# Kernel optimization log

Measured on AMD Instinct MI355X. Metric: run time of the kernel, lower is better.

Reference implementation:

```python
"""Hybrid bidirectional encoder layer: parallel head groups (Fourier mixing + 2-D neighbourhood attention)
sharing one combined input projection and one output projection, followed by a gated MLP with a
centred depthwise convolution over positions. Every sub-layer is modulated adaLN-style by a
per-sequence conditioning vector c. A single final RMSNorm closes the trunk.

Inputs:  x (BATCH, SEQ, D_MODEL) float32, c (BATCH, D_MODEL) float32, plus per-layer parameters
         stacked on a leading DEPTH axis.
Output:  (BATCH, SEQ, D_MODEL)
"""
import math
import jax, jax.numpy as jnp
from jax import lax

D_MODEL = 1024
BATCH = 8
SEQ = 2048
DEPTH = 1

GRID_W = 64
MIX_WIDTH = D_MODEL
FOURIER_WIDTH = MIX_WIDTH // 2
N_FOURIER_GROUPS = 4
FG_DIM = FOURIER_WIDTH // N_FOURIER_GROUPS
NA_WIDTH = MIX_WIDTH - FOURIER_WIDTH
HEAD_DIM = 64
NA_HEADS = NA_WIDTH // HEAD_DIM
WIN_R_MAX = 8
WIN_C = 16
IN_COLS = FOURIER_WIDTH + 3 * NA_WIDTH
D_FF = 2816
CONV_W = 3
N_MOD = 6
EPS = 1e-6
NEG_INF = -1e30


def rms_norm(x, g):
    xf = x.astype(jnp.float32)
    y = xf * lax.rsqrt(jnp.mean(xf * xf, axis=-1, keepdims=True) + EPS)
    return (y * g.astype(jnp.float32)).astype(x.dtype)


def modulate(h, shift, scale):
    return h * (1.0 + scale[:, None, :]) + shift[:, None, :]


def fourier_mix(u, w_four):
    B, S, _ = u.shape
    ug = u.reshape(B, S, N_FOURIER_GROUPS, FG_DIM).astype(jnp.float32)
    f = jnp.fft.fft2(ug, axes=(1, 3), norm="ortho").real.astype(u.dtype)
    y = jnp.einsum("bsgc,gcd->bsgd", f, w_four)
    return y.reshape(B, S, FOURIER_WIDTH)


def neighbourhood_attention(q, k, v, rpb):
    B, S, _ = q.shape
    rows = S // GRID_W
    kr = min(WIN_R_MAX, rows)

    def to_grid(t):
        return t.reshape(B, rows, GRID_W, NA_HEADS, HEAD_DIM).transpose(0, 3, 1, 2, 4)

    qg, kg, vg = to_grid(q), to_grid(k), to_grid(v)

    r = jnp.arange(rows)
    row_start = jnp.clip(r - kr // 2, 0, rows - kr)
    row_idx = row_start[:, None] + jnp.arange(kr)
    kb = jnp.take(kg, row_idx, axis=2)
    vb = jnp.take(vg, row_idx, axis=2)

    cols = jnp.arange(GRID_W)
    col_start = jnp.clip(cols - WIN_C // 2, 0, GRID_W - WIN_C)
    valid = (cols[None, :] >= col_start[:, None]) & (cols[None, :] < col_start[:, None] + WIN_C)

    dr = row_idx - r[:, None]
    dc = jnp.clip(cols[None, :] - cols[:, None], -(WIN_C - 1), WIN_C - 1)
    bias = rpb.astype(jnp.float32)[:, dr + (WIN_R_MAX - 1)]
    bias = bias[..., dc + (WIN_C - 1)]
    bias = jnp.where(valid, bias, NEG_INF).transpose(0, 1, 3, 2, 4)

    scale = 1.0 / math.sqrt(HEAD_DIM)
    s = jnp.einsum("bhrqd,bhrikd->bhrqik", qg, kb).astype(jnp.float32) * scale + bias[None]
    p = jax.nn.softmax(s.reshape(s.shape[:4] + (kr * GRID_W,)), axis=-1)
    p = p.reshape(s.shape).astype(v.dtype)
    o = jnp.einsum("bhrqik,bhrikd->bhrqd", p, vb)
    return o.transpose(0, 2, 3, 1, 4).reshape(B, S, NA_WIDTH)


def dwconv_centred(u, w, b):
    up = jnp.pad(u, ((0, 0), (1, 1), (0, 0)))
    return up[:, :-2] * w[0] + up[:, 1:-1] * w[1] + up[:, 2:] * w[2] + b


def setup_inputs(seed: int = 0) -> dict:
    key = jax.random.key(seed)
    ks = jax.random.split(key, 20)
    L, D = DEPTH, D_MODEL
    nrm = jax.random.normal
    return {
        "x": nrm(ks[0], (BATCH, SEQ, D), jnp.float32),
        "c": nrm(ks[1], (BATCH, D), jnp.float32),
        "w_ada": nrm(ks[2], (L, D, N_MOD * D), jnp.float32) * (0.5 * D ** -0.5),
        "b_ada": nrm(ks[3], (L, N_MOD * D), jnp.float32) * 0.02,
        "g_mix": 1.0 + 0.02 * nrm(ks[4], (L, D), jnp.float32),
        "w_in": nrm(ks[5], (L, D, IN_COLS), jnp.float32) * D ** -0.5,
        "w_four": nrm(ks[6], (L, N_FOURIER_GROUPS, FG_DIM, FG_DIM), jnp.float32) * FG_DIM ** -0.5,
        "rpb": nrm(ks[7], (L, NA_HEADS, 2 * WIN_R_MAX - 1, 2 * WIN_C - 1), jnp.float32) * 0.1,
        "g_four_out": 1.0 + 0.02 * nrm(ks[8], (L, FOURIER_WIDTH), jnp.float32),
        "g_na_out": 1.0 + 0.02 * nrm(ks[9], (L, NA_WIDTH), jnp.float32),
        "w_out": nrm(ks[10], (L, MIX_WIDTH, D), jnp.float32) * MIX_WIDTH ** -0.5,
        "g_ffn": 1.0 + 0.02 * nrm(ks[11], (L, D), jnp.float32),
        "w_up": nrm(ks[12], (L, D, 2 * D_FF), jnp.float32) * D ** -0.5,
        "conv_w": nrm(ks[13], (L, CONV_W, 2 * D_FF), jnp.float32) * CONV_W ** -0.5,
        "conv_b": nrm(ks[14], (L, 2 * D_FF), jnp.float32) * 0.02,
        "w_down": nrm(ks[15], (L, D_FF, D), jnp.float32) * D_FF ** -0.5,
        "g_final": 1.0 + 0.02 * nrm(ks[16], (D,), jnp.float32),
    }


def reference(x, c, w_ada, b_ada, g_mix, w_in, w_four, rpb, g_four_out, g_na_out, w_out,
              g_ffn, w_up, conv_w, conv_b, w_down, g_final):
    D = D_MODEL
    cs = jax.nn.silu(c)
    for l in range(DEPTH):
        mod = cs @ w_ada[l] + b_ada[l]
        sh1, sc1, gt1, sh2, sc2, gt2 = [mod[:, i * D:(i + 1) * D] for i in range(N_MOD)]

        h = modulate(rms_norm(x, g_mix[l]), sh1, sc1)
        proj = h @ w_in[l]
        u_f = proj[..., :FOURIER_WIDTH]
        q = proj[..., FOURIER_WIDTH:FOURIER_WIDTH + NA_WIDTH]
        k = proj[..., FOURIER_WIDTH + NA_WIDTH:FOURIER_WIDTH + 2 * NA_WIDTH]
        v = proj[..., FOURIER_WIDTH + 2 * NA_WIDTH:]
        y_f = rms_norm(fourier_mix(u_f, w_four[l]), g_four_out[l])
        y_na = rms_norm(neighbourhood_attention(q, k, v, rpb[l]), g_na_out[l])
        y = jnp.concatenate([y_f, y_na], axis=-1) @ w_out[l]
        x = x + gt1[:, None, :] * y

        h2 = modulate(rms_norm(x, g_ffn[l]), sh2, sc2)
        up = dwconv_centred(h2 @ w_up[l], conv_w[l], conv_b[l])
        a = jax.nn.silu(up[..., :D_FF]) * up[..., D_FF:]
        x = x + gt2[:, None, :] * (a @ w_down[l])
    return rms_norm(x, g_final)
```

## Files before the change

### kernel.hip

```cpp
#include <hip/hip_runtime.h>
#include <hip/hip_cooperative_groups.h>
#include <cstdio>
namespace cg = cooperative_groups;

#ifndef REPEAT_MASK
#define REPEAT_MASK 0
#endif
#ifndef MK_PER_PHASE
#define MK_PER_PHASE 0
#endif

#define LAS __attribute__((address_space(3)))
typedef unsigned short bf16_t;
typedef short bf16x8 __attribute__((ext_vector_type(8)));
typedef float f32x4 __attribute__((ext_vector_type(4)));
typedef float f32x2 __attribute__((ext_vector_type(2)));
typedef unsigned u32x4 __attribute__((ext_vector_type(4)));
typedef unsigned u32x2 __attribute__((ext_vector_type(2)));

constexpr int DM = 1024, NBATCH = 8, SEQ = 2048, NTOK = NBATCH * SEQ, DFF = 2816, NMOD = 6 * DM;
constexpr float EPS = 1e-6f;
constexpr int NTHREADS = 512, NWAVES = 8;
constexpr int LDS_STAGE = 131072, LDS_EXTRA = 20480, LDS_BYTES = LDS_STAGE + LDS_EXTRA;

constexpr size_t MiB = 1u << 20;
constexpr size_t WS_MOD = 0;
constexpr size_t WS_BAR = 512 * 1024;
constexpr size_t WS_SSQ1 = 1 * MiB;
constexpr size_t WS_SSQ2 = 2 * MiB;
constexpr size_t WS_WQK = 3 * MiB;
constexpr size_t WS_WA = 5 * MiB;
constexpr size_t WS_WOUT = 8 * MiB;
constexpr size_t WS_WUP = 10 * MiB;
constexpr size_t WS_WDN = 21 * MiB;
constexpr size_t WS_CS = 27 * MiB;
constexpr size_t WS_H = 47 * MiB;
constexpr size_t WS_VT = 79 * MiB;
constexpr size_t WS_QK = 95 * MiB;
constexpr size_t WS_VTA = 127 * MiB;
constexpr size_t WS_PQ = 31 * MiB;
constexpr size_t WS_YCAT = 178 * MiB;
constexpr size_t WS_A = 79 * MiB;
constexpr size_t WS_SIDE = 167 * MiB;
constexpr size_t WS_HE = 143 * MiB;
constexpr size_t WS_HO = 159 * MiB;
constexpr size_t WS_X1B = 210 * MiB;
constexpr size_t WS_END = 242 * MiB;

struct Params {
    const float *x, *c, *w_ada, *b_ada, *g_mix, *w_in, *w_four, *rpb, *g_four_out, *g_na_out, *w_out, *g_ffn, *w_up, *conv_w, *conv_b, *w_down, *g_final;
    float* out; unsigned char* ws;
    int ph_lo, ph_hi;
};

__device__ __forceinline__ unsigned cvt_pk_bf16(float lo, float hi) { unsigned r; asm volatile("v_cvt_pk_bf16_f32 %0, %1, %2" : "=v"(r) : "v"(lo), "v"(hi)); return r; }
__device__ __forceinline__ float bf_lo(unsigned w) { return __uint_as_float(w << 16); }
__device__ __forceinline__ float bf_hi(unsigned w) { return __uint_as_float(w & 0xffff0000u); }
__device__ __forceinline__ float wave_sum(float v) {
#pragma unroll
    for (int o = 1; o < 64; o <<= 1) v += __shfl_xor(v, o);
    return v;
}
__device__ __forceinline__ float silu_f(float v) { return v * __builtin_amdgcn_rcpf(1.0f + __expf(-v)); }
template <int CTRL> __device__ __forceinline__ float dpp_f(float v) {
    return __builtin_bit_cast(float, __builtin_amdgcn_mov_dpp(__builtin_bit_cast(int, v), CTRL, 0xF, 0xF, true));
}

#define XB_TMO      128
#define XB_XCNT(j)  (256  + 64 * (j))
#define XB_XSUB(j)  (1280 + 64 * (j))
#define XB_XGEN(j)  (2304 + 64 * (j))
#define XB_TOP      3328
#define XB_TOPGEN   3392
#define XCD_BAR_WORDS 3456
#define XB_SPIN_CAP (1u << 20)
__device__ __forceinline__ unsigned xb_ld(unsigned* p)              { return __hip_atomic_load(p, __ATOMIC_RELAXED, __HIP_MEMORY_SCOPE_AGENT); }
__device__ __forceinline__ unsigned xb_add(unsigned* p, unsigned v) { return __hip_atomic_fetch_add(p, v, __ATOMIC_RELAXED, __HIP_MEMORY_SCOPE_AGENT); }
__device__ __forceinline__ unsigned xb_xcc_id() { return (unsigned)__builtin_amdgcn_s_getreg((3 << 11) | 20) & 0xFu; }
#define XB_SPIN(cond, bar) do { unsigned _sp = 0; while (cond) { __builtin_amdgcn_s_sleep(1); \
    if ((++_sp & 255u) == 0u) { if (xb_ld(&(bar)[XB_TMO])) break; if (_sp > XB_SPIN_CAP) { atomicAdd(&(bar)[XB_TMO], 1u); break; } } } } while (0)
struct XcdBarrier { unsigned* bar; unsigned x; volatile LAS unsigned* st; unsigned G; };
__device__ __forceinline__ XcdBarrier xcd_barrier_post(unsigned* bar, volatile LAS unsigned* st, unsigned G) {
    XcdBarrier b; b.bar = bar; b.x = xb_xcc_id(); b.st = st; b.G = G;
    if (threadIdx.x == 0) (void)xb_add(&bar[XB_XCNT(b.x)], 1u);
    return b;
}
__device__ __forceinline__ void xcd_barrier_complete(unsigned* bar, unsigned x, unsigned& nloc, unsigned& nx, const unsigned G) {
    unsigned sum, cnt, mine, sp = 0u;
    for (;;) {
        sum = 0u; cnt = 0u; mine = 0u;
#pragma unroll
        for (unsigned j = 0; j < 16; ++j) { const unsigned c = xb_ld(&bar[XB_XCNT(j)]); sum += c; cnt += (c > 0u) ? 1u : 0u; mine = (j == x) ? c : mine; }
        if (sum == G) break;
        __builtin_amdgcn_s_sleep(1);
        if ((++sp & 255u) == 0u) { if (xb_ld(&bar[XB_TMO])) break; if (sp > XB_SPIN_CAP) { atomicAdd(&bar[XB_TMO], 1u); break; } }
    }
    nloc = mine > 0u ? mine : 1u; nx = cnt > 0u ? cnt : 1u;
}
__device__ __forceinline__ void xcd_barrier(const XcdBarrier& b) {
    asm volatile("s_waitcnt vmcnt(0)" ::: "memory");
    __syncthreads();
    if (threadIdx.x == 0) {
        unsigned* bar = b.bar;
        __builtin_amdgcn_s_waitcnt(0);
        unsigned nloc = b.st[0], nx = b.st[1];
        if (nloc == 0u) { xcd_barrier_complete(bar, b.x, nloc, nx, b.G); b.st[0] = nloc; b.st[1] = nx; }
        const unsigned old = xb_add(&bar[XB_XSUB(b.x)], 1u);
        const unsigned gen = old / nloc;
        if (old + 1u == (gen + 1u) * nloc) {
            __builtin_amdgcn_fence(__ATOMIC_RELEASE, "agent");
            asm volatile("s_waitcnt vmcnt(0)" ::: "memory");
            const unsigned og = xb_add(&bar[XB_TOP], 1u);
            const unsigned tg = og / nx;
            if (og + 1u == (tg + 1u) * nx) xb_add(&bar[XB_TOPGEN], 1u);
            else XB_SPIN(xb_ld(&bar[XB_TOPGEN]) == tg, bar);
            __builtin_amdgcn_fence(__ATOMIC_ACQUIRE, "agent");
            xb_add(&bar[XB_XGEN(b.x)], 1u);
            asm volatile("s_waitcnt vmcnt(0)" ::: "memory");
        } else {
            XB_SPIN(xb_ld(&bar[XB_XGEN(b.x)]) == gen, bar);
            __builtin_amdgcn_fence(__ATOMIC_ACQUIRE, "agent");
            asm volatile("s_waitcnt vmcnt(0)" ::: "memory");
        }
    }
    __syncthreads();
}

__device__ __forceinline__ void group_barrier(unsigned* ctr, unsigned& gen, unsigned nmemb) {
    asm volatile("s_waitcnt vmcnt(0)" ::: "memory");
    __syncthreads();
    ++gen;
    if (threadIdx.x == 0) {
        __builtin_amdgcn_fence(__ATOMIC_RELEASE, "agent");
        asm volatile("s_waitcnt vmcnt(0)" ::: "memory");
        (void)xb_add(ctr, 1u);
        const unsigned target = gen * nmemb; unsigned sp = 0;
        while (xb_ld(ctr) < target) { __builtin_amdgcn_s_sleep(1); if (++sp > (1u << 22)) break; }
        __builtin_amdgcn_fence(__ATOMIC_ACQUIRE, "agent");
        asm volatile("s_waitcnt vmcnt(0)" ::: "memory");
    }
    __syncthreads();
}

namespace pg8 {
constexpr int BM = 256, BK = 64, HALF = 128, HTB = HALF * BK * 2, NXCD = 8, WGM = 8;
__device__ __forceinline__ int lds_byte(int r, int c) { const int st = (r >> 4) * 2 + (c >> 5), rr = r & 15, cc = c & 31, ob = rr * 64 + cc * 2; return st * 1024 + (ob ^ (((ob >> 9) & 1) << 5)); }
__device__ __forceinline__ void stage_rc(int b, int& R, int& C) { const int st = b / 1024, sb = b % 1024, swz = sb ^ (((sb >> 9) & 1) << 5); R = (st >> 1) * 16 + swz / 64; C = (st & 1) * 32 + (swz % 64) / 2; }
__device__ __forceinline__ int perm32(int rho) { const int n = rho >> 4, i = rho & 15; return 8 * (i >> 2) + 4 * n + (i & 3); }

struct Unit { const char* pa; const char* pb; char* po; float* sp; int rp, RS, CS; int pm, pn; };

__device__ __forceinline__ void tile_map(int wgid, int nM, int nN, int& pm, int& pn) {
    const int nwg = nM * nN;
    { const int q = nwg / NXCD, r = nwg % NXCD, xcd = wgid % NXCD, off = wgid / NXCD; wgid = (xcd < r ? xcd * (q + 1) : r * (q + 1) + (xcd - r) * q) + off; }
    const int nig = WGM * nN, gid = wgid / nig, fm = gid * WGM, gsz = (nM - fm) < WGM ? (nM - fm) : WGM;
    pm = fm + ((wgid % nig) % gsz); pn = (wgid % nig) / gsz;
}

template <class Epi, class Sched>
__device__ __forceinline__ void gemm_phase(LAS unsigned char* lds, const int K, const Sched& S, const Epi& E) {
    const int tid = threadIdx.x, wid = __builtin_amdgcn_readfirstlane(tid >> 6), lane = tid & 63, wr = wid >> 2, wc = wid & 3, fr = lane & 15, fq = lane >> 4;
    const int nt = K / BK;
    unsigned voffA[2], voffB[2];
#pragma unroll
    for (int i = 0; i < 2; ++i) { int R, C; stage_rc(tid * 16 + i * 8192, R, C); const int Rb = Epi::PERM ? ((R & ~31) + perm32(R & 31)) : R;
        voffA[i] = (unsigned)(R * K + C) * 2u; voffB[i] = (unsigned)(Rb * K + C) * 2u; }
    const size_t kstep = (size_t)(BK * 2);
    const size_t hstep = (size_t)HALF * K * 2;
    const unsigned ldsw = (unsigned)wid * 1024u;
    const int aoff = lds_byte(wr * 64 + fr, fq * 8), boff = lds_byte(wc * 32 + fr, fq * 8);
#define PG8_SA(b, h) (((b) * 2 + (h)) * HTB)
#define PG8_SB(b, h) ((4 + (b) * 2 + (h)) * HTB)
#define PG8_STAGE(bufoff, gbase, voff) do { _Pragma("unroll") for (int _i = 0; _i < 2; ++_i) \
        __builtin_amdgcn_global_load_lds((const unsigned*)((const char*)(gbase) + (voff)[_i]), (LAS unsigned*)(lds + (bufoff) + ldsw + _i * 8192), 16, 0, 0); } while (0)
#define PG8_LDA(dst, b, h) do { _Pragma("unroll") for (int m = 0; m < 4; ++m) _Pragma("unroll") for (int k = 0; k < 2; ++k) dst[m][k] = *(const LAS bf16x8*)(lds + PG8_SA(b, h) + aoff + m * 2048 + k * 1024); } while (0)
#define PG8_LDB(dst, b, h) do { _Pragma("unroll") for (int n = 0; n < 2; ++n) _Pragma("unroll") for (int k = 0; k < 2; ++k) dst[n][k] = *(const LAS bf16x8*)(lds + PG8_SB(b, h) + boff + n * 2048 + k * 1024); } while (0)
#define PG8_MMA(ai, bj, At, Bt) do { __builtin_amdgcn_s_setprio(1); _Pragma("unroll") for (int m = 0; m < 4; ++m) _Pragma("unroll") for (int n = 0; n < 2; ++n) _Pragma("unroll") for (int k = 0; k < 2; ++k) \
        acc[ai][bj][m][n] = __builtin_amdgcn_mfma_f32_16x16x32_bf16(Bt[n][k], At[m][k], acc[ai][bj][m][n], 0, 0, 0); __builtin_amdgcn_s_setprio(0); } while (0)
#define PG8_WAIT_V(n) asm volatile("s_waitcnt vmcnt(" #n ")" ::: "memory")
#define PG8_WAIT_L(n) asm volatile("s_waitcnt lgkmcnt(" #n ")" ::: "memory")
#define PG8_BAR __builtin_amdgcn_s_barrier()
#define PG8_SCHED __builtin_amdgcn_sched_barrier(0)
    Unit cur, nxt; int ui = 0;
    if (!S.next(0, cur)) return;
    f32x4 acc[2][2][4][2];
#pragma unroll
    for (int a = 0; a < 2; ++a)
#pragma unroll
        for (int b = 0; b < 2; ++b)
#pragma unroll
            for (int m = 0; m < 4; ++m)
#pragma unroll
                for (int n = 0; n < 2; ++n) acc[a][b][m][n] = (f32x4){0.f, 0.f, 0.f, 0.f};
    bf16x8 At[4][2], B0[2][2], B1[2][2];
    const char* cA = cur.pa; const char* cB = cur.pb;
    PG8_STAGE(PG8_SB(0, 0), cB, voffB); PG8_STAGE(PG8_SA(0, 0), cA, voffA); PG8_STAGE(PG8_SB(0, 1), cB + hstep, voffB); PG8_STAGE(PG8_SA(0, 1), cA + hstep, voffA);
    if (wr == 1) PG8_BAR;
    PG8_WAIT_V(4); PG8_BAR;
    PG8_STAGE(PG8_SB(1, 0), cB + kstep, voffB); PG8_STAGE(PG8_SA(1, 0), cA + kstep, voffA); PG8_STAGE(PG8_SB(1, 1), cB + hstep + kstep, voffB);
    PG8_WAIT_V(6); PG8_BAR;
    for (;;) {
        const bool has_next = S.next(ui + 1, nxt);
        const char* nA = has_next ? nxt.pa : cA; const char* nB = has_next ? nxt.pb : cB;
        for (int t = 0; t < nt; t += 2) {
            const bool last = (t == nt - 2);
            const char* a1 = cA + (size_t)(t + 1) * kstep;
            const char* a2 = last ? nA : cA + (size_t)(t + 2) * kstep; const char* b2 = last ? nB : cB + (size_t)(t + 2) * kstep;
            const char* a3 = a2 + kstep; const char* b3 = b2 + kstep;
            PG8_LDB(B0, 0, 0); PG8_SCHED; PG8_LDA(At, 0, 0); PG8_STAGE(PG8_SA(1, 1), a1 + hstep, voffA);
            PG8_WAIT_L(8); PG8_BAR; PG8_WAIT_L(0); PG8_MMA(0, 0, At, B0); PG8_BAR; PG8_SCHED;
            PG8_LDB(B1, 0, 1); PG8_STAGE(PG8_SB(0, 0), b2, voffB);
            PG8_BAR; PG8_WAIT_L(0); PG8_MMA(0, 1, At, B1); PG8_BAR;
            PG8_LDA(At, 0, 1); PG8_STAGE(PG8_SA(0, 0), a2, voffA);
            PG8_BAR; PG8_WAIT_L(0); PG8_MMA(1, 0, At, B0); PG8_BAR; PG8_SCHED;
            PG8_STAGE(PG8_SB(0, 1), b2 + hstep, voffB);
            PG8_WAIT_V(6); PG8_BAR; PG8_MMA(1, 1, At, B1); PG8_BAR;
            PG8_LDB(B0, 1, 0); PG8_SCHED; PG8_LDA(At, 1, 0); PG8_STAGE(PG8_SA(0, 1), a2 + hstep, voffA);
            PG8_WAIT_L(8); PG8_BAR; PG8_WAIT_L(0); PG8_MMA(0, 0, At, B0); PG8_BAR; PG8_SCHED;
            PG8_LDB(B1, 1, 1); PG8_STAGE(PG8_SB(1, 0), b3, voffB);
            PG8_BAR; PG8_WAIT_L(0); PG8_MMA(0, 1, At, B1); PG8_BAR;
            PG8_LDA(At, 1, 1); PG8_STAGE(PG8_SA(1, 0), a3, voffA);
            PG8_BAR; PG8_WAIT_L(0); PG8_MMA(1, 0, At, B0); PG8_BAR; PG8_SCHED;
            PG8_STAGE(PG8_SB(1, 1), b3 + hstep, voffB);
            PG8_WAIT_V(6); PG8_BAR; PG8_MMA(1, 1, At, B1); PG8_BAR;
        }
        if constexpr (!Epi::AFTER_DRAIN) E(acc, cur, wr, wc, fr, fq);
        if (!has_next) break;
#pragma unroll
        for (int a = 0; a < 2; ++a)
#pragma unroll
            for (int b = 0; b < 2; ++b)
#pragma unroll
                for (int m = 0; m < 4; ++m)
#pragma unroll
                    for (int n = 0; n < 2; ++n) acc[a][b][m][n] = (f32x4){0.f, 0.f, 0.f, 0.f};
        cur = nxt; cA = nA; cB = nB; ++ui;
    }
    PG8_WAIT_V(0);
    if (wr == 0) PG8_BAR;
    PG8_BAR;
    if constexpr (Epi::AFTER_DRAIN) E.fused(acc, cur, wr, wc, fr, fq, lds, wid, lane);
#undef PG8_SA
#undef PG8_SB
#undef PG8_STAGE
#undef PG8_LDA
#undef PG8_LDB
#undef PG8_MMA
#undef PG8_WAIT_V
#undef PG8_WAIT_L
#undef PG8_BAR
#undef PG8_SCHED
}

struct EpiTileBf16 {
    static constexpr bool PERM = true, AFTER_DRAIN = false;
    __device__ __forceinline__ void operator()(const f32x4 (&acc)[2][2][4][2], const Unit& u, int wr, int wc, int fr, int fq) const {
        bf16_t* base = (bf16_t*)u.po + (size_t)wr * u.RS + (size_t)fr * u.rp + (size_t)(wc >> 1) * u.CS + (wc & 1) * 32 + 8 * fq;
#pragma unroll
        for (int ai = 0; ai < 2; ++ai)
#pragma unroll
            for (int m = 0; m < 4; ++m) { bf16_t* rowp = base + (size_t)(2 * ai) * u.RS + (size_t)(m * 16) * u.rp;
#pragma unroll
                for (int bj = 0; bj < 2; ++bj) { const f32x4 v0 = acc[ai][bj][m][0], v1 = acc[ai][bj][m][1];
                    u32x4 w; w.x = cvt_pk_bf16(v0[0], v0[1]); w.y = cvt_pk_bf16(v0[2], v0[3]); w.z = cvt_pk_bf16(v1[0], v1[1]); w.w = cvt_pk_bf16(v1[2], v1[3]);
                    *(u32x4*)(rowp + (size_t)(2 * bj) * u.CS) = w; } }
        if (u.sp) {
#pragma unroll
            for (int ai = 0; ai < 2; ++ai)
#pragma unroll
                for (int m = 0; m < 4; ++m) { float s = 0.f;
#pragma unroll
                    for (int bj = 0; bj < 2; ++bj)
#pragma unroll
                        for (int n = 0; n < 2; ++n) { const f32x4 v = acc[ai][bj][m][n]; s += (v[0] - v[1]) + (v[2] - v[3]); }
                    s += __shfl_xor(s, 16); s += __shfl_xor(s, 32);
                    if (fq == 0) u.sp[(size_t)(ai * HALF + wr * 64 + m * 16 + fr) * 32 + wc] = s; }
        }
    }
};
struct EpiResid {
    static constexpr bool PERM = false, AFTER_DRAIN = false;
    const float* base; float* out; const float* gate; float* ssq;
    __device__ __forceinline__ void operator()(const f32x4 (&acc)[2][2][4][2], const Unit& u, int wr, int wc, int fr, int fq) const {
        const int row0 = u.pm * BM + wr * 64 + fr, col0 = u.pn * BM + wc * 32 + 4 * fq, b = u.pm >> 3;
        f32x4 gv[2][2];
#pragma unroll
        for (int bj = 0; bj < 2; ++bj)
#pragma unroll
            for (int n = 0; n < 2; ++n) gv[bj][n] = *(const f32x4*)(gate + (size_t)b * NMOD + col0 + bj * HALF + n * 16);
#pragma unroll
        for (int ai = 0; ai < 2; ++ai)
#pragma unroll
            for (int m = 0; m < 4; ++m) { const int row = row0 + ai * HALF + m * 16; const size_t off = (size_t)row * DM + col0; float s = 0.f;
#pragma unroll
                for (int bj = 0; bj < 2; ++bj)
#pragma unroll
                    for (int n = 0; n < 2; ++n) { const f32x4 xv = *(const f32x4*)(base + off + bj * HALF + n * 16); const f32x4 o = xv + gv[bj][n] * acc[ai][bj][m][n];
                        *(f32x4*)(out + off + bj * HALF + n * 16) = o; s += (o[0] * o[0] + o[1] * o[1]) + (o[2] * o[2] + o[3] * o[3]); }
                s += __shfl_xor(s, 16); s += __shfl_xor(s, 32);
                if (fq == 0) ssq[(size_t)row * 16 + u.pn * 4 + wc] = s; }
    }
};
struct EpiUp {
    static constexpr bool PERM = true, AFTER_DRAIN = false;
    bf16_t* A; bf16_t* side; const float* cw; const float* cb;
    __device__ __forceinline__ void operator()(f32x4 (&acc)[2][2][4][2], const Unit& u, int wr, int wc, int fr, int fq) const {
        const int J0 = u.pn * 128 + wc * 32 + fq * 8;
        if (fr < 2 || fr >= 14) {
            const int slot = fr < 2 ? fr : fr - 12;
#pragma unroll
            for (int ai = 0; ai < 2; ++ai) { const int chunk = u.pm * 4 + ai * 2 + wr;
#pragma unroll
                for (int bj = 0; bj < 2; ++bj) { const f32x4 a0 = fr < 2 ? acc[ai][bj][0][0] : acc[ai][bj][3][0], a1 = fr < 2 ? acc[ai][bj][0][1] : acc[ai][bj][3][1];
                    u32x4 w; w.x = cvt_pk_bf16(a0[0], a0[1]); w.y = cvt_pk_bf16(a0[2], a0[3]); w.z = cvt_pk_bf16(a1[0], a1[1]); w.w = cvt_pk_bf16(a1[2], a1[3]);
                    *(u32x4*)(side + (size_t)(chunk * 4 + slot) * (2 * DFF) + bj * DFF + J0) = w; } }
        }
        const bool f0 = (fr == 0), f15 = (fr == 15);
#pragma unroll
        for (int bj = 0; bj < 2; ++bj)
#pragma unroll
            for (int n = 0; n < 2; ++n) {
                const int col = bj * DFF + J0 + n * 4;
                const f32x4 k0 = *(const f32x4*)(cw + col), k1 = *(const f32x4*)(cw + 2 * DFF + col), k2 = *(const f32x4*)(cw + 4 * DFF + col), kb = *(const f32x4*)(cb + col);
#pragma unroll
                for (int ai = 0; ai < 2; ++ai) {
                    const f32x4 c0 = acc[ai][bj][0][n], c1 = acc[ai][bj][1][n], c2 = acc[ai][bj][2][n], c3 = acc[ai][bj][3][n];
                    f32x4 o0, o1, o2, o3;
#pragma unroll
                    for (int j = 0; j < 4; ++j) {
                        const float r0 = dpp_f<0x121>(c0[j]), r1 = dpp_f<0x121>(c1[j]), r2 = dpp_f<0x121>(c2[j]), r3 = dpp_f<0x121>(c3[j]);
                        const float l0 = dpp_f<0x12F>(c0[j]), l1 = dpp_f<0x12F>(c1[j]), l2 = dpp_f<0x12F>(c2[j]), l3 = dpp_f<0x12F>(c3[j]);
                        o0[j] = k0[j] * r0 + k1[j] * c0[j] + k2[j] * (f15 ? l1 : l0) + kb[j];
                        o1[j] = k0[j] * (f0 ? r0 : r1) + k1[j] * c1[j] + k2[j] * (f15 ? l2 : l1) + kb[j];
                        o2[j] = k0[j] * (f0 ? r1 : r2) + k1[j] * c2[j] + k2[j] * (f15 ? l3 : l2) + kb[j];
                        o3[j] = k0[j] * (f0 ? r2 : r3) + k1[j] * c3[j] + k2[j] * l3 + kb[j];
                    }
                    asm volatile("" : "+v"(o0), "+v"(o1), "+v"(o2), "+v"(o3));
                    acc[ai][bj][0][n] = o0; acc[ai][bj][1][n] = o1; acc[ai][bj][2][n] = o2; acc[ai][bj][3][n] = o3;
                }
            }
#pragma unroll
        for (int ai = 0; ai < 2; ++ai) { const int chunk = u.pm * 4 + ai * 2 + wr;
#pragma unroll
            for (int m = 0; m < 4; ++m) {
                const f32x4 g0 = acc[ai][0][m][0], g1 = acc[ai][0][m][1], v0 = acc[ai][1][m][0], v1 = acc[ai][1][m][1];
                u32x4 w; w.x = cvt_pk_bf16(silu_f(g0[0]) * v0[0], silu_f(g0[1]) * v0[1]); w.y = cvt_pk_bf16(silu_f(g0[2]) * v0[2], silu_f(g0[3]) * v0[3]);
                w.z = cvt_pk_bf16(silu_f(g1[0]) * v1[0], silu_f(g1[1]) * v1[1]); w.w = cvt_pk_bf16(silu_f(g1[2]) * v1[2], silu_f(g1[3]) * v1[3]);
                const bool valid = !((m == 0 && f0) || (m == 3 && f15));
                if (valid) *(u32x4*)(A + (size_t)(chunk * 64 + m * 16 + fr) * DFF + J0) = w;
            } }
    }
};
struct PanelSsq {
    float* xbuf; unsigned* cnt;
    __device__ __forceinline__ void run(const f32x4 (&v)[2][2][4][2], const Unit& u, int wr, int wc, int fr, int fq, LAS unsigned char* lds, int wid, int lane) const {
        LAS float* P = (LAS float*)lds; LAS float* S = (LAS float*)(lds + 4096);
#pragma unroll
        for (int ai = 0; ai < 2; ++ai)
#pragma unroll
            for (int m = 0; m < 4; ++m) { float s = 0.f;
#pragma unroll
                for (int bj = 0; bj < 2; ++bj)
#pragma unroll
                    for (int n = 0; n < 2; ++n) { const f32x4 x = v[ai][bj][m][n]; s += (x[0] * x[0] + x[1] * x[1]) + (x[2] * x[2] + x[3] * x[3]); }
                s += __shfl_xor(s, 16); s += __shfl_xor(s, 32);
                if (fq == 0) P[(ai * HALF + wr * 64 + m * 16 + fr) * 4 + wc] = s; }
        asm volatile("s_waitcnt lgkmcnt(0)" ::: "memory"); __builtin_amdgcn_s_barrier(); asm volatile("" ::: "memory");
        const int row = wid * 32 + (lane & 31);
        if (lane < 32) { const f32x4 a = *(const LAS f32x4*)(P + row * 4);
            __hip_atomic_store(xbuf + ((size_t)(u.pm * BM + row) * 4 + u.pn), (a[0] + a[1]) + (a[2] + a[3]), __ATOMIC_RELAXED, __HIP_MEMORY_SCOPE_AGENT); }
        asm volatile("s_waitcnt vmcnt(0)" ::: "memory");
        if (lane == 0) __hip_atomic_fetch_add(cnt + 64 * u.pm, 1u, __ATOMIC_RELAXED, __HIP_MEMORY_SCOPE_AGENT);
        if (wid == 0) { unsigned sp = 0;
            while ((unsigned)__builtin_amdgcn_readfirstlane(__hip_atomic_load(cnt + 64 * u.pm, __ATOMIC_RELAXED, __HIP_MEMORY_SCOPE_AGENT)) < 32u) { __builtin_amdgcn_s_sleep(2); if (++sp > (1u << 22)) break; }
            __builtin_amdgcn_fence(__ATOMIC_ACQUIRE, "agent"); }
        asm volatile("s_waitcnt vmcnt(0) lgkmcnt(0)" ::: "memory"); __builtin_amdgcn_s_barrier(); asm volatile("" ::: "memory");
        if (lane < 32) { const float* slot = xbuf + (size_t)(u.pm * BM + row) * 4; float t = 0.f;
#pragma unroll
            for (int k = 0; k < 4; ++k) t += __hip_atomic_load(slot + k, __ATOMIC_RELAXED, __HIP_MEMORY_SCOPE_AGENT);
            S[row] = 1.0f / sqrtf(t * (1.0f / DM) + EPS); }
        asm volatile("s_waitcnt lgkmcnt(0)" ::: "memory"); __builtin_amdgcn_s_barrier(); asm volatile("" ::: "memory");
    }
};
struct EpiResidNormMod {
    static constexpr bool PERM = false, AFTER_DRAIN = true;
    const float* base; bf16_t* x1b; const float* mod; int gate_off, sh_off, sc_off; const float* g; bf16_t* hn; PanelSsq st;
    __device__ __forceinline__ void fused(f32x4 (&acc)[2][2][4][2], const Unit& u, int wr, int wc, int fr, int fq, LAS unsigned char* lds, int wid, int lane) const {
        const int row0 = u.pm * BM + wr * 64 + fr, col0 = u.pn * BM + wc * 32 + 4 * fq, b = u.pm >> 3;
        const float* modb = mod + (size_t)b * NMOD + col0;
        { f32x4 gv[2][2];
#pragma unroll
          for (int bj = 0; bj < 2; ++bj)
#pragma unroll
            for (int n = 0; n < 2; ++n) gv[bj][n] = *(const f32x4*)(modb + gate_off + bj * HALF + n * 16);
#pragma unroll
          for (int ai = 0; ai < 2; ++ai)
#pragma unroll
            for (int m = 0; m < 4; ++m) { const size_t off = (size_t)(row0 + ai * HALF + m * 16) * DM + col0;
#pragma unroll
                for (int bj = 0; bj < 2; ++bj)
#pragma unroll
                    for (int n = 0; n < 2; ++n) { const f32x4 xv = *(const f32x4*)(base + off + bj * HALF + n * 16); const f32x4 o = xv + gv[bj][n] * acc[ai][bj][m][n];
                        u32x2 w; w.x = cvt_pk_bf16(o[0], o[1]); w.y = cvt_pk_bf16(o[2], o[3]); *(u32x2*)(x1b + off + bj * HALF + n * 16) = w; acc[ai][bj][m][n] = o; }
                asm volatile("" ::: "memory"); } }
        st.run(acc, u, wr, wc, fr, fq, lds, wid, lane);
        const LAS float* S = (const LAS float*)(lds + 4096);
#pragma unroll
        for (int bj = 0; bj < 2; ++bj)
#pragma unroll
            for (int n = 0; n < 2; ++n) { const int co = bj * HALF + n * 16;
                const f32x4 gg = *(const f32x4*)(g + col0 + co), sh = *(const f32x4*)(modb + sh_off + co), sc = *(const f32x4*)(modb + sc_off + co);
                const f32x4 mul = gg * (1.0f + sc);
#pragma unroll
                for (int ai = 0; ai < 2; ++ai)
#pragma unroll
                    for (int m = 0; m < 4; ++m) { const int r = ai * HALF + wr * 64 + m * 16 + fr; const float rstd = S[r];
                        const f32x4 h = (acc[ai][bj][m][n] * rstd) * mul + sh;
                        u32x2 w; w.x = cvt_pk_bf16(h[0], h[1]); w.y = cvt_pk_bf16(h[2], h[3]);
                        *(u32x2*)(hn + (size_t)(u.pm * BM + r) * DM + col0 + co) = w; } }
    }
};
struct EpiResidNormOut {
    static constexpr bool PERM = false, AFTER_DRAIN = true;
    const bf16_t* x1b; float* out; const float* mod; int gate_off; const float* g; PanelSsq st;
    __device__ __forceinline__ void fused(f32x4 (&acc)[2][2][4][2], const Unit& u, int wr, int wc, int fr, int fq, LAS unsigned char* lds, int wid, int lane) const {
        const int row0 = u.pm * BM + wr * 64 + fr, col0 = u.pn * BM + wc * 32 + 4 * fq, b = u.pm >> 3;
        const float* modb = mod + (size_t)b * NMOD + col0;
        { f32x4 gv[2][2];
#pragma unroll
          for (int bj = 0; bj < 2; ++bj)
#pragma unroll
            for (int n = 0; n < 2; ++n) gv[bj][n] = *(const f32x4*)(modb + gate_off + bj * HALF + n * 16);
#pragma unroll
          for (int ai = 0; ai < 2; ++ai)
#pragma unroll
            for (int m = 0; m < 4; ++m) { const size_t off = (size_t)(row0 + ai * HALF + m * 16) * DM + col0;
#pragma unroll
                for (int bj = 0; bj < 2; ++bj)
#pragma unroll
                    for (int n = 0; n < 2; ++n) { const u32x2 xw = *(const u32x2*)(x1b + off + bj * HALF + n * 16); const f32x4 xv = (f32x4){bf_lo(xw.x), bf_hi(xw.x), bf_lo(xw.y), bf_hi(xw.y)};
                        acc[ai][bj][m][n] = xv + gv[bj][n] * acc[ai][bj][m][n]; }
                asm volatile("" : "+v"(acc[ai][0][m][0]), "+v"(acc[ai][0][m][1]), "+v"(acc[ai][1][m][0]), "+v"(acc[ai][1][m][1]));
                asm volatile("" ::: "memory"); } }
        st.run(acc, u, wr, wc, fr, fq, lds, wid, lane);
        const LAS float* S = (const LAS float*)(lds + 4096);
        f32x4 gg[2][2];
#pragma unroll
        for (int bj = 0; bj < 2; ++bj)
#pragma unroll
            for (int n = 0; n < 2; ++n) gg[bj][n] = *(const f32x4*)(g + col0 + bj * HALF + n * 16);
#pragma unroll
        for (int ai = 0; ai < 2; ++ai)
#pragma unroll
            for (int m = 0; m < 4; ++m) { const int r = ai * HALF + wr * 64 + m * 16 + fr; const float rstd = S[r]; float* rowp = out + (size_t)(u.pm * BM + r) * DM + col0;
#pragma unroll
                for (int bj = 0; bj < 2; ++bj)
#pragma unroll
                    for (int n = 0; n < 2; ++n) *(f32x4*)(rowp + bj * HALF + n * 16) = (acc[ai][bj][m][n] * rstd) * gg[bj][n];
                asm volatile("" ::: "memory"); }
    }
};
}

struct SchedP2 {
    const char *H, *HE, *HO, *WQK, *WA; char *QK, *VT, *VTA; float* SP; int G, c;
    __device__ __forceinline__ bool next(int i, pg8::Unit& u) const {
        const int L = i * G + c; if (L >= 512) return false;
        constexpr size_t tstep = (size_t)256 * DM * 2;
        u.sp = nullptr;
        if (L < 256) { int pm, pn; pg8::tile_map(L, 64, 4, pm, pn); u.pm = pm; u.pn = pn; u.pa = H + pm * tstep; u.pb = WQK + pn * tstep;
            const int b = pm >> 3, s0 = (pm & 7) * 256, head0 = (pn & 1) * 4;
            u.po = QK + (size_t)(pn >> 1) * (16u << 20) + ((size_t)((b * 8 + head0) * SEQ + s0) * 64) * 2; u.rp = 64; u.RS = 64 * 64; u.CS = SEQ * 64; }
        else if (L < 384) { int pm, pn; pg8::tile_map(L - 256, 2, 64, pm, pn); u.pm = 4 + pm; u.pn = pn; u.pa = WA + (size_t)(4 + pm) * tstep; u.pb = H + pn * tstep;
            const int b = pn >> 3;
            u.po = VTA + ((size_t)((b * 8 + 4 * pm) * 32 + 4 * (pn & 7)) * 4096) * 2; u.rp = 64; u.RS = 32 * 4096; u.CS = 4096; }
        else { const int which = (L - 384) >> 6; int pm, pn; pg8::tile_map((L - 384) & 63, 2, 32, pm, pn); u.pm = which * 2 + pm; u.pn = pn;
            u.pa = WA + (size_t)(which * 2 + pm) * tstep; u.pb = (which ? HO : HE) + pn * tstep;
            const int b = pn >> 2, st = pn & 3;
            u.po = VT + (size_t)which * (8u << 20) + ((size_t)(b * 512 + pm * 256) * 1024 + st * 256) * 2; u.rp = 1024; u.RS = 64 * 1024; u.CS = 64;
            if (!which) u.sp = SP + ((size_t)(b * 512 + pm * 256) * 32 + st * 4); }
        return true;
    }
};
struct SchedFourier {
    const char *CS, *VT; char* PQ; int G, c;
    __device__ __forceinline__ bool next(int i, pg8::Unit& u) const {
        const int L = i * G + c; if (L >= 128) return false;
        int pm, pn; pg8::tile_map(L, 8, 16, pm, pn); u.pm = pm; u.pn = pn;
        constexpr size_t tstep = (size_t)256 * 1024 * 2;
        u.pa = CS + pm * tstep; u.pb = VT + (size_t)(pm >> 2) * (8u << 20) + pn * tstep; u.po = PQ + ((size_t)pm * 256 * 4096 + pn * 256) * 2; u.rp = 4096; u.RS = 64 * 4096; u.CS = 64; u.sp = nullptr;
        return true;
    }
};
struct SchedPlain {
    const char *A, *B; int nM, nN, K, G, c;
    __device__ __forceinline__ bool next(int i, pg8::Unit& u) const {
        const int L = i * G + c; if (L >= nM * nN) return false;
        int pm, pn; pg8::tile_map(L, nM, nN, pm, pn); u.pm = pm; u.pn = pn;
        const size_t tstep = (size_t)256 * K * 2;
        u.pa = A + pm * tstep; u.pb = B + pn * tstep; u.po = nullptr; u.sp = nullptr; u.rp = 0; u.RS = 0; u.CS = 0;
        return true;
    }
};

__device__ __forceinline__ void p0_mod_item(const Params& p, LAS unsigned char* lds, int item) {
    LAS float* cs = (LAS float*)lds;
    LAS float* red = (LAS float*)(lds + 32768);
    const int tid = threadIdx.x;
    for (int u = tid; u < NBATCH * DM; u += NTHREADS) { const float v = p.c[u]; cs[u] = v / (1.0f + __expf(-v)); }
    __syncthreads();
    const int j0 = item * 64, l16 = tid & 15, rs = tid >> 4;
    f32x4 acc[8];
#pragma unroll
    for (int b = 0; b < 8; ++b) acc[b] = (f32x4){0.f, 0.f, 0.f, 0.f};
#pragma unroll 32
    for (int pass = 0; pass < 32; ++pass) { const int i = pass * 32 + rs; const f32x4 w = *(const f32x4*)(p.w_ada + (size_t)i * NMOD + j0 + 4 * l16);
#pragma unroll
        for (int b = 0; b < 8; ++b) acc[b] += cs[b * DM + i] * w; }
#pragma unroll
    for (int b = 0; b < 8; ++b) *(LAS f32x4*)(red + (rs * 8 + b) * 64 + 4 * l16) = acc[b];
    __syncthreads();
    { const int b = tid >> 6, col = tid & 63; float s = p.b_ada[j0 + col];
#pragma unroll 8
      for (int r = 0; r < 32; ++r) s += red[(r * 8 + b) * 64 + col];
      ((float*)(p.ws + WS_MOD))[(size_t)b * NMOD + j0 + col] = s; }
    asm volatile("s_waitcnt vmcnt(0)" ::: "memory");
    __syncthreads();
    if (tid == 0) {
        __builtin_amdgcn_fence(__ATOMIC_RELEASE, "agent");
        asm volatile("s_waitcnt vmcnt(0)" ::: "memory");
        __hip_atomic_fetch_add((unsigned*)(p.ws + WS_BAR) + 3712, 1u, __ATOMIC_RELAXED, __HIP_MEMORY_SCOPE_AGENT);
    }
}
typedef float f32x16 __attribute__((ext_vector_type(16)));
__device__ __forceinline__ void p0_fold_item(const Params& p, LAS unsigned char* lds, int item) {
    LAS float* Wf = (LAS float*)lds;
    LAS float* Gm = (LAS float*)(lds + 65536);
    LAS float* wt = (LAS float*)(lds + 131072);
    const int tid = threadIdx.x, lane = tid & 63, w = tid >> 6, which = item >> 6, g = (item >> 4) & 3, ib = (item & 15) * 64;
    for (int u = tid; u < 4096; u += NTHREADS) *(LAS f32x4*)(Wf + 4 * u) = *(const f32x4*)(p.w_four + (size_t)g * 16384 + 4 * u);
    __syncthreads();
    {
        const int mt = w >> 1, nt0 = (w & 1) * 2, li = lane & 31, lk = lane >> 5, c = mt * 32 + li;
        f32x16 acc0, acc1;
#pragma unroll
        for (int r = 0; r < 16; ++r) { acc0[r] = 0.f; acc1[r] = 0.f; }
#pragma unroll 4
        for (int ks = 0; ks < 64; ++ks) { const int e = 2 * ks + lk; const float ang = (float)((c * e) & 127) * (1.0f / 128.0f);
            const float a = (which ? __builtin_amdgcn_sinf(ang) : __builtin_amdgcn_cosf(ang)) * 0.08838834764831845f;
            const float b0 = Wf[e * 128 + nt0 * 32 + li], b1 = Wf[e * 128 + nt0 * 32 + 32 + li];
            acc0 = __builtin_amdgcn_mfma_f32_32x32x2f32(a, b0, acc0, 0, 0, 0); acc1 = __builtin_amdgcn_mfma_f32_32x32x2f32(a, b1, acc1, 0, 0, 0); }
#pragma unroll
        for (int r = 0; r < 16; ++r) { const int row = mt * 32 + (r & 3) + 8 * (r >> 2) + 4 * lk; Gm[row * 128 + nt0 * 32 + li] = acc0[r]; Gm[row * 128 + nt0 * 32 + 32 + li] = acc1[r]; }
    }
    for (int sub = 0; sub < 2; ++sub) { const int i0 = ib + sub * 32;
    for (int u = tid; u < 4096; u += NTHREADS) { const int il = u >> 7, c = u & 127; wt[il * 129 + c] = p.w_in[(size_t)(i0 + il) * 2048 + g * 128 + c]; }
    __syncthreads();
    {
        const int li = lane & 15, lk = lane >> 4;
        f32x4 acc0 = (f32x4){0.f, 0.f, 0.f, 0.f}, acc1 = (f32x4){0.f, 0.f, 0.f, 0.f};
#pragma unroll 4
        for (int ks = 0; ks < 32; ++ks) { const int c = 4 * ks + lk; const float a = Gm[c * 128 + 16 * w + li], b0 = wt[li * 129 + c], b1 = wt[(16 + li) * 129 + c];
            acc0 = __builtin_amdgcn_mfma_f32_16x16x4f32(a, b0, acc0, 0, 0, 0); acc1 = __builtin_amdgcn_mfma_f32_16x16x4f32(a, b1, acc1, 0, 0, 0); }
        bf16_t* WA = (bf16_t*)(p.ws + WS_WA);
#pragma unroll
        for (int r = 0; r < 4; ++r) { const int d = 16 * w + lk * 4 + r; bf16_t* rowp = WA + (size_t)(which * 512 + g * 128 + d) * DM + i0;
            rowp[li] = (bf16_t)(cvt_pk_bf16(acc0[r], 0.f) & 0xffffu); rowp[16 + li] = (bf16_t)(cvt_pk_bf16(acc1[r], 0.f) & 0xffffu); }
    }
    __syncthreads();
    }
}
__device__ __forceinline__ void p0_transpose_item(const float* W, int ldw, int ncol0, int K, bf16_t* WT, int orow, const float* gk, LAS float* scr, int kb, int lane) {
    const int k0 = 64 * kb;
    float v[32];
#pragma unroll
    for (int i = 0; i < 32; ++i) v[i] = W[(size_t)(k0 + 2 * i + (lane >> 5)) * ldw + ncol0 + (lane & 31)];
// ... 402 lines not shown
```

Baseline: 578.8 us.

## Permute A-row staging in up-projection so conv neighbours sit in same lane

Adds an A-operand row permutation for the up-projection GEMM so that each lane's four m-fragments hold four consecutive sequence positions. The depthwise 3-tap convolution then uses mostly in-register neighbours, with only one DPP shift per edge, in place of eight DPP shifts and selects per element. Halo side-writes and the output row indexing are adjusted to the new mapping. The permuted global addresses may change coalescing of the A loads, and the halo logic needs the new layout to be exactly right.

```diff
diff --git a/kernel.hip b/kernel.hip
--- a/kernel.hip
+++ b/kernel.hip
@@ -164,7 +164,8 @@
     unsigned voffA[2], voffB[2];
 #pragma unroll
     for (int i = 0; i < 2; ++i) { int R, C; stage_rc(tid * 16 + i * 8192, R, C); const int Rb = Epi::PERM ? ((R & ~31) + perm32(R & 31)) : R;
-        voffA[i] = (unsigned)(R * K + C) * 2u; voffB[i] = (unsigned)(Rb * K + C) * 2u; }
+        const int Ra = Epi::APERM ? ((R & 64) + 4 * (R & 15) + ((R >> 4) & 3)) : R;
+        voffA[i] = (unsigned)(Ra * K + C) * 2u; voffB[i] = (unsigned)(Rb * K + C) * 2u; }
     const size_t kstep = (size_t)(BK * 2);
     const size_t hstep = (size_t)HALF * K * 2;
     const unsigned ldsw = (unsigned)wid * 1024u;
@@ -253,7 +254,7 @@
 }
 
 struct EpiTileBf16 {
-    static constexpr bool PERM = true, AFTER_DRAIN = false;
+    static constexpr bool PERM = true, AFTER_DRAIN = false, APERM = false;
     __device__ __forceinline__ void operator()(const f32x4 (&acc)[2][2][4][2], const Unit& u, int wr, int wc, int fr, int fq) const {
         bf16_t* base = (bf16_t*)u.po + (size_t)wr * u.RS + (size_t)fr * u.rp + (size_t)(wc >> 1) * u.CS + (wc & 1) * 32 + 8 * fq;
 #pragma unroll
@@ -279,7 +280,7 @@
     }
 };
 struct EpiResid {
-    static constexpr bool PERM = false, AFTER_DRAIN = false;
+    static constexpr bool PERM = false, AFTER_DRAIN = false, APERM = false;
     const float* base; float* out; const float* gate; float* ssq;
     __device__ __forceinline__ void operator()(const f32x4 (&acc)[2][2][4][2], const Unit& u, int wr, int wc, int fr, int fq) const {
         const int row0 = u.pm * BM + wr * 64 + fr, col0 = u.pn * BM + wc * 32 + 4 * fq, b = u.pm >> 3;
@@ -302,20 +303,21 @@
     }
 };
 struct EpiUp {
-    static constexpr bool PERM = true, AFTER_DRAIN = false;
+    static constexpr bool PERM = true, AFTER_DRAIN = false, APERM = true;
     bf16_t* A; bf16_t* side; const float* cw; const float* cb;
     __device__ __forceinline__ void operator()(f32x4 (&acc)[2][2][4][2], const Unit& u, int wr, int wc, int fr, int fq) const {
         const int J0 = u.pn * 128 + wc * 32 + fq * 8;
-        if (fr < 2 || fr >= 14) {
-            const int slot = fr < 2 ? fr : fr - 12;
+        const bool f0 = (fr == 0), f15 = (fr == 15);
+        if (f0 || f15) {
 #pragma unroll
             for (int ai = 0; ai < 2; ++ai) { const int chunk = u.pm * 4 + ai * 2 + wr;
 #pragma unroll
-                for (int bj = 0; bj < 2; ++bj) { const f32x4 a0 = fr < 2 ? acc[ai][bj][0][0] : acc[ai][bj][3][0], a1 = fr < 2 ? acc[ai][bj][0][1] : acc[ai][bj][3][1];
-                    u32x4 w; w.x = cvt_pk_bf16(a0[0], a0[1]); w.y = cvt_pk_bf16(a0[2], a0[3]); w.z = cvt_pk_bf16(a1[0], a1[1]); w.w = cvt_pk_bf16(a1[2], a1[3]);
-                    *(u32x4*)(side + (size_t)(chunk * 4 + slot) * (2 * DFF) + bj * DFF + J0) = w; } }
+                for (int bj = 0; bj < 2; ++bj)
+#pragma unroll
+                    for (int q = 0; q < 2; ++q) { const f32x4 a0 = f0 ? acc[ai][bj][q][0] : acc[ai][bj][2 + q][0], a1 = f0 ? acc[ai][bj][q][1] : acc[ai][bj][2 + q][1];
+                        u32x4 w; w.x = cvt_pk_bf16(a0[0], a0[1]); w.y = cvt_pk_bf16(a0[2], a0[3]); w.z = cvt_pk_bf16(a1[0], a1[1]); w.w = cvt_pk_bf16(a1[2], a1[3]);
+                        *(u32x4*)(side + (size_t)(chunk * 4 + (f0 ? q : 2 + q)) * (2 * DFF) + bj * DFF + J0) = w; } }
         }
-        const bool f0 = (fr == 0), f15 = (fr == 15);
 #pragma unroll
         for (int bj = 0; bj < 2; ++bj)
 #pragma unroll
@@ -325,16 +327,10 @@
 #pragma unroll
                 for (int ai = 0; ai < 2; ++ai) {
                     const f32x4 c0 = acc[ai][bj][0][n], c1 = acc[ai][bj][1][n], c2 = acc[ai][bj][2][n], c3 = acc[ai][bj][3][n];
-                    f32x4 o0, o1, o2, o3;
-#pragma unroll
-                    for (int j = 0; j < 4; ++j) {
-                        const float r0 = dpp_f<0x121>(c0[j]), r1 = dpp_f<0x121>(c1[j]), r2 = dpp_f<0x121>(c2[j]), r3 = dpp_f<0x121>(c3[j]);
-                        const float l0 = dpp_f<0x12F>(c0[j]), l1 = dpp_f<0x12F>(c1[j]), l2 = dpp_f<0x12F>(c2[j]), l3 = dpp_f<0x12F>(c3[j]);
-                        o0[j] = k0[j] * r0 + k1[j] * c0[j] + k2[j] * (f15 ? l1 : l0) + kb[j];
-                        o1[j] = k0[j] * (f0 ? r0 : r1) + k1[j] * c1[j] + k2[j] * (f15 ? l2 : l1) + kb[j];
-                        o2[j] = k0[j] * (f0 ? r1 : r2) + k1[j] * c2[j] + k2[j] * (f15 ? l3 : l2) + kb[j];
-                        o3[j] = k0[j] * (f0 ? r2 : r3) + k1[j] * c3[j] + k2[j] * l3 + kb[j];
-                    }
+                    f32x4 pv, nx;
+#pragma unroll
+                    for (int j = 0; j < 4; ++j) { pv[j] = dpp_f<0x111>(c3[j]); nx[j] = dpp_f<0x101>(c0[j]); }
+                    f32x4 o0 = k0 * pv + k1 * c0 + k2 * c1 + kb, o1 = k0 * c0 + k1 * c1 + k2 * c2 + kb, o2 = k0 * c1 + k1 * c2 + k2 * c3 + kb, o3 = k0 * c2 + k1 * c3 + k2 * nx + kb;
                     asm volatile("" : "+v"(o0), "+v"(o1), "+v"(o2), "+v"(o3));
                     acc[ai][bj][0][n] = o0; acc[ai][bj][1][n] = o1; acc[ai][bj][2][n] = o2; acc[ai][bj][3][n] = o3;
                 }
@@ -347,7 +343,7 @@
                 u32x4 w; w.x = cvt_pk_bf16(silu_f(g0[0]) * v0[0], silu_f(g0[1]) * v0[1]); w.y = cvt_pk_bf16(silu_f(g0[2]) * v0[2], silu_f(g0[3]) * v0[3]);
                 w.z = cvt_pk_bf16(silu_f(g1[0]) * v1[0], silu_f(g1[1]) * v1[1]); w.w = cvt_pk_bf16(silu_f(g1[2]) * v1[2], silu_f(g1[3]) * v1[3]);
                 const bool valid = !((m == 0 && f0) || (m == 3 && f15));
-                if (valid) *(u32x4*)(A + (size_t)(chunk * 64 + m * 16 + fr) * DFF + J0) = w;
+                if (valid) *(u32x4*)(A + (size_t)(chunk * 64 + 4 * fr + m) * DFF + J0) = w;
             } }
     }
 };
@@ -383,7 +379,7 @@
     }
 };
 struct EpiResidNormMod {
-    static constexpr bool PERM = false, AFTER_DRAIN = true;
+    static constexpr bool PERM = false, AFTER_DRAIN = true, APERM = false;
     const float* base; bf16_t* x1b; const float* mod; int gate_off, sh_off, sc_off; const float* g; bf16_t* hn; PanelSsq st;
     __device__ __forceinline__ void fused(f32x4 (&acc)[2][2][4][2], const Unit& u, int wr, int wc, int fr, int fq, LAS unsigned char* lds, int wid, int lane) const {
         const int row0 = u.pm * BM + wr * 64 + fr, col0 = u.pn * BM + wc * 32 + 4 * fq, b = u.pm >> 3;
@@ -421,7 +417,7 @@
     }
 };
 struct EpiResidNormOut {
-    static constexpr bool PERM = false, AFTER_DRAIN = true;
+    static constexpr bool PERM = false, AFTER_DRAIN = true, APERM = false;
     const bf16_t* x1b; float* out; const float* mod; int gate_off; const float* g; PanelSsq st;
     __device__ __forceinline__ void fused(f32x4 (&acc)[2][2][4][2], const Unit& u, int wr, int wc, int fr, int fq, LAS unsigned char* lds, int wid, int lane) const {
         const int row0 = u.pm * BM + wr * 64 + fr, col0 = u.pn * BM + wc * 32 + 4 * fq, b = u.pm >> 3;
```

Measured after the change: 574.6 us. Within noise of the previous version (-0.7%).
